# Performance work log

Hardware: AMD Instinct MI355X
Metric: run time of the kernel (lower is better)

Reference implementation:

```python
"""Hybrid bidirectional diffusion / flow-matching backbone over latent tokens with a context prefix.

Inputs:
  x      (BATCH, SEQ, D_MODEL)      noisy latent tokens, flattened grid, row = t // GRID_W, col = t % GRID_W
  c      (BATCH, D_MODEL)           per-sample conditioning (timestep + pooled condition)
  ctx    (BATCH, CTX_LEN, D_MODEL)  context tokens (un-noised prefix, no positions)
  c_ctx  (D_MODEL,)                 learned modulation vector for context tokens
  plus per-layer parameters (stacked per mixer type).
Layer i uses mixer (i mod 3): 0 = Fourier token mixing, 1 = bidirectional mLSTM, 2 = grouped-query
attention with 2-D axial rotary positions. Each layer: RMSNorm -> adaLN shift/scale -> mixer branch
(gated by SiLU path) -> out projection -> adaLN-gated residual add. Output: final RMSNorm of the
latent stream, shape (BATCH, SEQ, D_MODEL).
"""
import functools
import jax, jax.numpy as jnp
from jax import lax

D_MODEL = 2048
BATCH = 16
SEQ = 2048
DEPTH = 4

GRID_W = 64
CTX_LEN = 256
N_MIXERS = 3
EPS = 1e-6

F_GROUPS = 4
M_HEADS = 8
M_DQK = D_MODEL // (2 * M_HEADS)
M_DV = D_MODEL // M_HEADS
M_QK = M_HEADS * M_DQK
M_V = M_HEADS * M_DV
M_CHUNK = 64
M_IN = 2 * M_QK + 3 * M_V + 4 * M_HEADS
A_HEADS = 16
A_KV = 4
A_HD = 128
A_GROUP = A_HEADS // A_KV
A_Q = A_HEADS * A_HD
A_KVW = A_KV * A_HD
A_IN = 2 * A_Q + 2 * A_KVW
A_BLOCK = 128
A_ROT_AXIS = A_HD // 2
ROPE_THETA = 10000.0

N_FNET = (DEPTH + 2) // 3
N_MLSTM = (DEPTH + 1) // 3
N_ATTN = DEPTH // 3


def _rmsnorm(x, g):
    x32 = x.astype(jnp.float32)
    y = x32 * lax.rsqrt(jnp.mean(x32 * x32, axis=-1, keepdims=True) + EPS)
    return (y * g.astype(jnp.float32)).astype(x.dtype)


def _fourier_mix(h):
    B, T, D = h.shape
    hg = h.astype(jnp.float32).reshape(B, T, F_GROUPS, D // F_GROUPS)
    y = jnp.fft.fft2(hg, axes=(1, 3), norm='ortho').real
    return y.reshape(B, T, D).astype(h.dtype)


def _fnet_branch(h, w_gate, w_out):
    return (_fourier_mix(h) * jax.nn.silu(h @ w_gate)) @ w_out


def _mlstm_chunk(carry, xs, emit):
    C, n, m = carry
    q, k, v, ig, lf = xs
    L = lf.shape[-1]
    b = jnp.cumsum(lf, axis=-1)
    b_end = b[..., -1]
    g = b_end[..., None] - b + ig
    m_new = jnp.maximum(b_end + m, jnp.max(g, axis=-1))
    w = jnp.exp(g - m_new[..., None])
    decay = jnp.exp(b_end + m - m_new)
    C_new = decay[..., None, None] * C + jnp.einsum('bhsd,bhse->bhde', k * w[..., None], v)
    n_new = decay[..., None] * n + jnp.einsum('bhs,bhsd->bhd', w, k)
    if not emit:
        return (C_new, n_new, m_new), None
    order = jnp.tril(jnp.ones((L, L), dtype=bool))
    dmat = jnp.where(order, b[..., :, None] - b[..., None, :] + ig[..., None, :], -jnp.inf)
    inter = b + m[..., None]
    m_t = jnp.maximum(inter, jnp.max(dmat, axis=-1))
    s = jnp.einsum('bhtd,bhsd->bhts', q, k) * jnp.exp(dmat - m_t[..., None])
    a = jnp.exp(inter - m_t)
    num = a[..., None] * jnp.einsum('bhtd,bhde->bhte', q, C) + jnp.einsum('bhts,bhse->bhte', s, v)
    den = a * jnp.einsum('bhtd,bhd->bht', q, n) + jnp.sum(s, axis=-1)
    h = num / jnp.maximum(jnp.abs(den), jnp.exp(-m_t))[..., None]
    return (C_new, n_new, m_new), h


def _mlstm_scan(q, k, v, ig, lf, state, emit):
    B, NH, T, _ = q.shape
    nc = T // M_CHUNK

    def to_chunks(a):
        a = a.reshape(a.shape[:2] + (nc, M_CHUNK) + a.shape[3:])
        return jnp.moveaxis(a, 2, 0)

    xs = (to_chunks(q), to_chunks(k), to_chunks(v), to_chunks(ig), to_chunks(lf))
    state, h = lax.scan(functools.partial(_mlstm_chunk, emit=emit), state, xs)
    if emit:
        h = jnp.moveaxis(h, 0, 2).reshape(B, NH, T, M_DV)
    return state, h


def _mlstm_bidir(q, k, v, ig_f, lf_f, ig_b, lf_b, st_f, st_b, emit):
    st_f, h_f = _mlstm_scan(q, k, v, ig_f, lf_f, st_f, emit)
    flip = lambda a: jnp.flip(a, axis=2)
    st_b, h_b = _mlstm_scan(flip(q), flip(k), flip(v), flip(ig_b), flip(lf_b), st_b, emit)
    h = (h_f + flip(h_b)) if emit else None
    return st_f, st_b, h


def _mlstm_branch(h_lat, h_ctx, w_in, b_gate, hn, w_out, ctx_out):
    f32 = jnp.float32
    idx = [M_QK, 2 * M_QK, 2 * M_QK + M_V, 2 * M_QK + 2 * M_V, 2 * M_QK + 2 * M_V + 4 * M_HEADS]

    def project(h):
        B, T, _ = h.shape
        q, k, v, o, g, z = jnp.split(h @ w_in, idx, axis=-1)
        heads = lambda a, d: a.reshape(B, T, M_HEADS, d).transpose(0, 2, 1, 3).astype(f32)
        q = heads(q, M_DQK) * (M_DQK ** -0.5)
        k = heads(k, M_DQK)
        v = heads(v, M_DV)
        g = (g.astype(f32) + b_gate.astype(f32)).reshape(B, T, 4, M_HEADS).transpose(2, 0, 3, 1)
        ig_f, fg_f, ig_b, fg_b = g[0], g[1], g[2], g[3]
        scan_in = (q, k, v, ig_f, jax.nn.log_sigmoid(fg_f), ig_b, jax.nn.log_sigmoid(fg_b))
        return scan_in, o, z

    def finish(h, o, z):
        B, _, T, _ = h.shape
        h = h.transpose(0, 2, 1, 3)
        y = jax.nn.sigmoid(o.astype(f32)).reshape(B, T, M_HEADS, M_DV) * h
        y = _rmsnorm(y, hn.reshape(M_HEADS, M_DV)).reshape(B, T, M_V).astype(z.dtype)
        return (y * jax.nn.silu(z)) @ w_out

    B = h_ctx.shape[0]
    zero = (jnp.zeros((B, M_HEADS, M_DQK, M_DV), f32), jnp.zeros((B, M_HEADS, M_DQK), f32),
            jnp.zeros((B, M_HEADS), f32))
    ctx_in, o_c, z_c = project(h_ctx)
    st_f, st_b, h_c = _mlstm_bidir(*ctx_in, zero, zero, emit=ctx_out)
    lat_in, o_x, z_x = project(h_lat)
    _, _, h_x = _mlstm_bidir(*lat_in, st_f, st_b, emit=True)
    y_lat = finish(h_x, o_x, z_x)
    y_ctx = finish(h_c, o_c, z_c) if ctx_out else None
    return y_lat, y_ctx


def _rope_tables(T):
    rows = T // GRID_W
    r = jnp.repeat(jnp.arange(rows), GRID_W).astype(jnp.float32)
    col = jnp.tile(jnp.arange(GRID_W), rows).astype(jnp.float32)
    freqs = ROPE_THETA ** (-jnp.arange(0, A_ROT_AXIS, 2, dtype=jnp.float32) / A_ROT_AXIS)
    ang = jnp.concatenate([r[:, None] * freqs, col[:, None] * freqs], axis=-1)
    return jnp.cos(ang), jnp.sin(ang)


def _rope(x, cos, sin):
    x32 = x.astype(jnp.float32).reshape(x.shape[:-1] + (A_HD // 2, 2))
    x0, x1 = x32[..., 0], x32[..., 1]
    c = cos[None, :, None, :]
    s = sin[None, :, None, :]
    out = jnp.stack([x0 * c - x1 * s, x0 * s + x1 * c], axis=-1).reshape(x.shape)
    return out.astype(x.dtype)


def _attend(q, k, v):
    B, Tq = q.shape[:2]
    nb = Tq // A_BLOCK
    qb = jnp.moveaxis(q.reshape((B, nb, A_BLOCK) + q.shape[2:]), 1, 0)

    def one(qblk):
        s = jnp.einsum('bqkgd,bskd->bkgqs', qblk, k).astype(jnp.float32) * (A_HD ** -0.5)
        p = jax.nn.softmax(s, axis=-1).astype(v.dtype)
        return jnp.einsum('bkgqs,bskd->bqkgd', p, v)

    o = lax.map(one, qb)
    return jnp.moveaxis(o, 0, 1).reshape(B, Tq, A_Q)


def _attn_branch(h_lat, h_ctx, w_in, qn, kn, w_out, ctx_out):
    def project(h):
        B, T, _ = h.shape
        q, k, v, z = jnp.split(h @ w_in, [A_Q, A_Q + A_KVW, A_Q + 2 * A_KVW], axis=-1)
        q = _rmsnorm(q.reshape(B, T, A_HEADS, A_HD), qn)
        k = _rmsnorm(k.reshape(B, T, A_KV, A_HD), kn)
        v = v.reshape(B, T, A_KV, A_HD)
        return q, k, v, z

    group = lambda q: q.reshape(q.shape[:2] + (A_KV, A_GROUP, A_HD))
    qc, kc, vc, zc = project(h_ctx)
    qx, kx, vx, zx = project(h_lat)
    cos, sin = _rope_tables(h_lat.shape[1])
    qx = _rope(qx, cos, sin)
    kx = _rope(kx, cos, sin)
    k_all = jnp.concatenate([kx, kc], axis=1)
    v_all = jnp.concatenate([vx, vc], axis=1)
    y_lat = (_attend(group(qx), k_all, v_all) * jax.nn.silu(zx)) @ w_out
    y_ctx = ((_attend(group(qc), kc, vc) * jax.nn.silu(zc)) @ w_out) if ctx_out else None
    return y_lat, y_ctx


def setup_inputs(seed: int = 0) -> dict:
    key = jax.random.key(seed)
    ks = jax.random.split(key, 20)
    D = D_MODEL
    nrm = lambda k, shape, s: jax.random.normal(k, shape, jnp.float32) * s
    f_bias = jnp.linspace(3.0, 6.0, M_HEADS, dtype=jnp.float32)
    base = jnp.stack([jnp.zeros_like(f_bias), f_bias, jnp.zeros_like(f_bias), f_bias])
    b_gate = (base[None] + nrm(ks[11], (N_MLSTM, 4, M_HEADS), 0.1)).reshape(N_MLSTM, 4 * M_HEADS)
    return {
        'x': nrm(ks[0], (BATCH, SEQ, D), 1.0),
        'c': nrm(ks[1], (BATCH, D), 1.0),
        'ctx': nrm(ks[2], (BATCH, CTX_LEN, D), 1.0),
        'c_ctx': nrm(ks[3], (D,), 1.0),
        'ada_w': nrm(ks[4], (DEPTH, D, 3 * D), 0.5 * D ** -0.5),
        'ada_b': nrm(ks[5], (DEPTH, 3 * D), 0.01),
        'norm_g': 1.0 + nrm(ks[6], (DEPTH, D), 0.02),
        'fnet_w_gate': nrm(ks[7], (N_FNET, D, D), D ** -0.5),
        'fnet_w_out': nrm(ks[8], (N_FNET, D, D), D ** -0.5),
        'mlstm_w_in': nrm(ks[9], (N_MLSTM, D, M_IN), D ** -0.5),
        'mlstm_b_gate': b_gate,
        'mlstm_hn': 1.0 + nrm(ks[12], (N_MLSTM, M_V), 0.02),
        'mlstm_w_out': nrm(ks[13], (N_MLSTM, M_V, D), M_V ** -0.5),
        'attn_w_in': nrm(ks[14], (N_ATTN, D, A_IN), D ** -0.5),
        'attn_qn': 1.0 + nrm(ks[15], (N_ATTN, A_HD), 0.02),
        'attn_kn': 1.0 + nrm(ks[16], (N_ATTN, A_HD), 0.02),
        'attn_w_out': nrm(ks[17], (N_ATTN, A_Q, D), A_Q ** -0.5),
        'final_g': 1.0 + nrm(ks[18], (D,), 0.02),
    }


def reference(x, c, ctx, c_ctx, ada_w, ada_b, norm_g, fnet_w_gate, fnet_w_out, mlstm_w_in,
              mlstm_b_gate, mlstm_hn, mlstm_w_out, attn_w_in, attn_qn, attn_kn, attn_w_out, final_g):
    sc = jax.nn.silu(c)
    sc_ctx = jax.nn.silu(c_ctx)
    for i in range(DEPTH):
        kind = i % N_MIXERS
        j = i // N_MIXERS
        ctx_out = i != DEPTH - 1
        shift, scale, gate = jnp.split(sc @ ada_w[i] + ada_b[i], 3, axis=-1)
        hx = _rmsnorm(x, norm_g[i]) * (1.0 + scale[:, None]) + shift[:, None]
        hc = None
        if ctx_out or kind != 0:
            shift_c, scale_c, gate_c = jnp.split(sc_ctx @ ada_w[i] + ada_b[i], 3, axis=-1)
            hc = _rmsnorm(ctx, norm_g[i]) * (1.0 + scale_c) + shift_c
        if kind == 0:
            y_x = _fnet_branch(hx, fnet_w_gate[j], fnet_w_out[j])
            y_c = _fnet_branch(hc, fnet_w_gate[j], fnet_w_out[j]) if ctx_out else None
        elif kind == 1:
            y_x, y_c = _mlstm_branch(hx, hc, mlstm_w_in[j], mlstm_b_gate[j], mlstm_hn[j],
                                     mlstm_w_out[j], ctx_out)
        else:
            y_x, y_c = _attn_branch(hx, hc, attn_w_in[j], attn_qn[j], attn_kn[j],
                                    attn_w_out[j], ctx_out)
        x = x + gate[:, None] * y_x
        if ctx_out:
            ctx = ctx + gate_c * y_c
    return _rmsnorm(x, final_g)
```

## Files before the change

### kernel.hip

```cpp
#include <hip/hip_runtime.h>
#include <hip/hip_cooperative_groups.h>
#include <cstdio>
#include <cstdint>
namespace cg = cooperative_groups;

#define LAS __attribute__((address_space(3)))
#define DI __device__ __forceinline__
typedef unsigned short bf16_t;
typedef short bf16x8 __attribute__((ext_vector_type(8)));
typedef short s16x4 __attribute__((ext_vector_type(4)));
typedef float f32x2 __attribute__((ext_vector_type(2)));
typedef float f32x4 __attribute__((ext_vector_type(4)));
typedef float f32x16 __attribute__((ext_vector_type(16)));
typedef unsigned u32x2 __attribute__((ext_vector_type(2)));
typedef unsigned u32x4 __attribute__((ext_vector_type(4)));
typedef __bf16 bf16v2 __attribute__((ext_vector_type(2)));

constexpr int DM = 2048, NB = 16, TL = 2048, TC = 256, TB = TL + TC, NTOK = NB * TB;
constexpr int NWAVES = 8, NTHREADS = 512;
constexpr float EPS = 1e-6f;
constexpr int MOD_LD = 3 * DM;
constexpr int M_WA_ROWS = 6400, M_WB_ROWS = 3072;
constexpr size_t MiB = 1u << 20;
constexpr size_t WS_SCR_ = 301 * MiB;
constexpr size_t WS_MOD = 0;
constexpr size_t MOD_BYTES = (size_t)4 * 17 * MOD_LD * 4;
constexpr size_t WS_BAR = 1792 * 1024, ZERO_BYTES = 2 * MiB;
constexpr size_t WS_MODI = WS_SCR_ + 700 * MiB, MODI_BYTES = (size_t)4 * 17 * MOD_LD * 8;
constexpr float MODI_SCALE = 1073741824.f, MODI_INV = 9.313225746154785e-10f;
constexpr size_t WS_WFG = 2 * MiB, WS_WFO = 18 * MiB, WS_WMA = 34 * MiB, WS_WMB = 59 * MiB, WS_WMO = 71 * MiB, WS_WAI = 79 * MiB, WS_WAO = 99 * MiB;
constexpr size_t WS_DC = 107 * MiB, WS_DT = 108 * MiB, WS_DT2 = 124 * MiB, WS_CTXS = 125 * MiB, WS_H = 157 * MiB, WS_SCR = 301 * MiB;
constexpr size_t WS_END = 1024 * MiB;
constexpr size_t F_G = 0, F_PQX = 144 * MiB, F_PQC = 400 * MiB, F_A1 = 432 * MiB, F_NYQ = 496 * MiB;
constexpr size_t M_Q = 0, M_K = 72 * MiB, M_KVT = 144 * MiB, M_G32 = 360 * MiB, M_HF = 365 * MiB, M_HB = 509 * MiB, M_SO = 0, M_SZ = 144 * MiB;
constexpr size_t A_Q = 0, A_K = 144 * MiB, A_V = 180 * MiB, A_SZ = 216 * MiB;
static_assert(WS_SCR + M_HB + 144 * MiB <= WS_END, "ws map");
constexpr int LDS_BYTES = 147456 + 1024;

DI unsigned pk2(float a, float b) { f32x2 v = {a, b}; return __builtin_bit_cast(unsigned, __builtin_convertvector(v, bf16v2)); }
DI float bf_lo(unsigned w) { return __uint_as_float(w << 16); }
DI float bf_hi(unsigned w) { return __uint_as_float(w & 0xffff0000u); }
DI float wave_sum(float v) {
#pragma unroll
    for (int o = 1; o < 64; o <<= 1) v += __shfl_xor(v, o);
    return v;
}
DI int otid(int wv) { int t; asm volatile("v_mbcnt_lo_u32_b32 %0, -1, 0\n\tv_mbcnt_hi_u32_b32 %0, -1, %0" : "=v"(t)); return wv * 64 + t; }
DI float siluf(float x) { return x / (1.f + __expf(-x)); }
DI float sigmf(float x) { return 1.f / (1.f + __expf(-x)); }
DI void st_bf16x8(bf16_t* p, f32x4 a, f32x4 b) { u32x4 w = {pk2(a[0], a[1]), pk2(a[2], a[3]), pk2(b[0], b[1]), pk2(b[2], b[3])}; *(u32x4*)p = w; }
DI void ld_bf16x8(const bf16_t* p, f32x4& a, f32x4& b) { const u32x4 w = *(const u32x4*)p; a = (f32x4){bf_lo(w.x), bf_hi(w.x), bf_lo(w.y), bf_hi(w.y)}; b = (f32x4){bf_lo(w.z), bf_hi(w.z), bf_lo(w.w), bf_hi(w.w)}; }

DI f32x4 ldmod4(const long long* p) { return (f32x4){(float)p[0] * MODI_INV, (float)p[1] * MODI_INV, (float)p[2] * MODI_INV, (float)p[3] * MODI_INV}; }

struct Args { const float* in[18]; float* out; unsigned char* ws; int ph_lo, ph_hi; };

#define XB_TMO      128
#define XB_XCNT(j)  (256  + 64 * (j))
#define XB_XSUB(j)  (1280 + 64 * (j))
#define XB_XGEN(j)  (2304 + 64 * (j))
#define XB_TOP      3328
#define XB_TOPGEN   3392
#define XCD_BAR_WORDS 3456
#define XB_SPIN_CAP (1u << 18)

__device__ __forceinline__ unsigned xb_ld(unsigned* p)              { return __hip_atomic_load(p, __ATOMIC_RELAXED, __HIP_MEMORY_SCOPE_AGENT); }
__device__ __forceinline__ unsigned xb_add(unsigned* p, unsigned v) { return __hip_atomic_fetch_add(p, v, __ATOMIC_RELAXED, __HIP_MEMORY_SCOPE_AGENT); }
__device__ __forceinline__ unsigned xb_xcc_id() { return (unsigned)__builtin_amdgcn_s_getreg((3 << 11) | 20) & 0xFu; }
#define XB_SPIN(cond, bar) do { unsigned _sp = 0; while (cond) { __builtin_amdgcn_s_sleep(1); \
    if ((++_sp & 255u) == 0u) { if (xb_ld(&(bar)[XB_TMO])) break; if (_sp > XB_SPIN_CAP) { atomicAdd(&(bar)[XB_TMO], 1u); break; } } } } while (0)

struct XcdBarrier {
    unsigned* bar; unsigned x;
    volatile LAS unsigned* st;
};

__device__ __forceinline__ XcdBarrier xcd_barrier_post(unsigned* bar, volatile LAS unsigned* st, int wv) {
    XcdBarrier b; b.bar = bar; b.x = xb_xcc_id(); b.st = st;
    if (otid(wv) == 0) (void)xb_add(&bar[XB_XCNT(b.x)], 1u);
    return b;
}
__device__ __forceinline__ void xcd_barrier_complete(unsigned* bar, unsigned x, unsigned& nloc, unsigned& nx) {
    const unsigned G = gridDim.x * gridDim.y * gridDim.z;
    unsigned sum, cnt, mine, sp = 0u;
    for (;;) {
        sum = 0u; cnt = 0u; mine = 0u;
#pragma unroll
        for (unsigned j = 0; j < 16; ++j) { const unsigned c = xb_ld(&bar[XB_XCNT(j)]); sum += c; cnt += (c > 0u) ? 1u : 0u; mine = (j == x) ? c : mine; }
        if (sum == G) break;
        __builtin_amdgcn_s_sleep(1);
// ... 341 lines not shown
    DI void init(const bf16_t* DT_, const bf16_t* PQ_, int ld, int Kd, int coff, int nMt_) { DT = DT_ + coff; PQ = PQ_ + coff; nMt = nMt_; lda = ld; ldb = ld; K = Kd; total = NB * nMt_ * 8; }
    DI pg8::Unit unit(int idx) const {
        const int mt = idx % nMt, nt = (idx / nMt) % 8, b = idx / (nMt * 8);
        pg8::Unit u; u.a = (const char*)(DT + (size_t)mt * 256 * lda); u.b = (const char*)(PQ + ((size_t)b * DM + nt * 256) * ldb); u.i0 = b; u.i1 = mt; u.i2 = nt; return u;
    }
};

DI void resid_store(const Args& A, int layer, int pm, int row_l, int col, const float* modl, f32x4 v0, f32x4 v1) {
    const int b = pm / 9, tt = pm % 9;
    const float* gp = modl + (size_t)(tt < 8 ? b : 16) * MOD_LD + 2 * DM + col;
    const f32x4 g0 = *(const f32x4*)gp, g1 = *(const f32x4*)(gp + 4);
    bf16_t* XB = (bf16_t*)A.out;
    const size_t roff = ((size_t)pm * 256 + row_l) * DM + col;
    f32x4 x0, x1;
    if (layer == 0) {
        const float* src = (tt < 8) ? A.in[0] + ((size_t)b * TL + tt * 256 + row_l) * DM + col : A.in[2] + ((size_t)b * TC + row_l) * DM + col;
        x0 = *(const f32x4*)src; x1 = *(const f32x4*)(src + 4);
    } else ld_bf16x8(XB + roff, x0, x1);
    x0 = x0 + g0 * v0; x1 = x1 + g1 * v1;
    if (layer == 3) { float* dst = (float*)(A.ws + WS_SCR + F_PQX) + ((size_t)b * TL + tt * 256 + row_l) * DM + col; *(f32x4*)dst = x0; *(f32x4*)(dst + 4) = x1; }
    else st_bf16x8(XB + roff, x0, x1);
}

DI void fnet_layer(const Args& A, LAS unsigned char* lds, const XcdBarrier& gbar, int layer, int j, bool latonly, int wv) {
    unsigned char* ws = A.ws;
    const bf16_t* H = (const bf16_t*)(ws + WS_H); bf16_t* U = (bf16_t*)(ws + WS_H);
    bf16_t* Gt = (bf16_t*)(ws + WS_SCR + F_G); bf16_t* PQX = (bf16_t*)(ws + WS_SCR + F_PQX); bf16_t* PQC = (bf16_t*)(ws + WS_SCR + F_PQC);
    norm_phase(A, layer, latonly, wv);
    xcd_barrier(gbar, wv);
    {
        DescPlain D; D.init(H, (const bf16_t*)(ws + WS_WFG) + (size_t)j * DM * DM, 8, latonly);
        auto E = [=](const pg8::Unit& u, int row_l, int col_l, f32x4 v0, f32x4 v1) {
            f32x4 a, b;
#pragma unroll
            for (int q = 0; q < 4; ++q) { a[q] = siluf(v0[q]); b[q] = siluf(v1[q]); }
            st_bf16x8(Gt + ((size_t)u.i0 * 256 + row_l) * DM + u.i1 * 256 + col_l, a, b);
        };
        pg8::gemm_phase(lds, D, E, wv);
    }
    {
        DescChan D; D.init((const bf16_t*)(ws + WS_DC), H, latonly);
        auto E = [=](const pg8::Unit& u, int row_l, int col_l, f32x4 v0, f32x4 v1) {
            const int b = u.i0 >> 2, g = u.i0 & 3, mt = u.i1, half = mt >> 1, ch = g * 512 + (mt & 1) * 256 + row_l;
            bf16_t* dst = (u.i2 < 8) ? PQX + ((size_t)b * DM + ch) * 4096 + half * 2048 + u.i2 * 256 + col_l
                                     : PQC + ((size_t)b * DM + ch) * 512 + half * 256 + col_l;
            st_bf16x8(dst, v0, v1);
        };
        pg8::gemm_phase(lds, D, E, wv);
    }
    xcd_barrier(gbar, wv);
    bf16_t* A1 = (bf16_t*)(ws + WS_SCR + F_A1); float* NYQ = (float*)(ws + WS_SCR + F_NYQ);
    {
        const int tid = otid(wv), lane = tid & 63;
        for (int rr = blockIdx.x * NWAVES + wv; rr < NB * DM; rr += gridDim.x * NWAVES) {
            const bf16_t* pr = PQX + (size_t)rr * 4096; float acc = 0.f;
#pragma unroll
            for (int q = 0; q < 4; ++q) { f32x4 a, b; ld_bf16x8(pr + (q * 64 + lane) * 8, a, b); acc += (a[0] - a[1]) + (a[2] - a[3]) + (b[0] - b[1]) + (b[2] - b[3]); }
            acc = wave_sum(acc);
            if (lane == 0) NYQ[rr] = acc * 0.022097086912079608f;
        }
    }
    {
        DescT D; D.init((const bf16_t*)(ws + WS_DT), PQX, 4096, 2048, 0, 4);
        auto E = [=](const pg8::Unit& u, int row_l, int col_l, f32x4 v0, f32x4 v1) {
            st_bf16x8(A1 + ((size_t)u.i0 * 1024 + u.i1 * 256 + row_l) * DM + u.i2 * 256 + col_l, v0, v1);
        };
        pg8::gemm_phase(lds, D, E, wv);
    }
    xcd_barrier(gbar, wv);
    {
        DescT D; D.init((const bf16_t*)(ws + WS_DT), PQX, 4096, 2048, 2048, 4);
        auto E = [=](const pg8::Unit& u, int row_l, int col_l, f32x4 v0, f32x4 v1) {
            const int k = u.i1 * 256 + row_l, col = u.i2 * 256 + col_l;
            f32x4 a0, a1; ld_bf16x8(A1 + ((size_t)u.i0 * 1024 + k) * DM + col, a0, a1);
            const size_t off = ((size_t)u.i0 * TB + k) * DM + col;
            f32x4 g0, g1; ld_bf16x8(Gt + off, g0, g1);
            st_bf16x8(U + off, (a0 + v0) * g0, (a1 + v1) * g1);
            const size_t off2 = ((size_t)u.i0 * TB + (k == 0 ? 1024 : TL - k)) * DM + col;
            ld_bf16x8(Gt + off2, g0, g1);
            if (k == 0) { const float* nq = NYQ + (size_t)u.i0 * DM + col; a0 = *(const f32x4*)nq; a1 = *(const f32x4*)(nq + 4); v0 = (f32x4){0.f, 0.f, 0.f, 0.f}; v1 = v0; }
            st_bf16x8(U + off2, (a0 - v0) * g0, (a1 - v1) * g1);
        };
        pg8::gemm_phase(lds, D, E, wv);
    }
    if (!latonly) {
        DescT D; D.init((const bf16_t*)(ws + WS_DT2), PQC, 512, 512, 0, 1);
        auto E = [=](const pg8::Unit& u, int row_l, int col_l, f32x4 v0, f32x4 v1) {
            const size_t off = ((size_t)u.i0 * TB + TL + row_l) * DM + u.i2 * 256 + col_l;
            f32x4 g0, g1; ld_bf16x8(Gt + off, g0, g1);
            st_bf16x8(U + off, v0 * g0, v1 * g1);
        };
        pg8::gemm_phase(lds, D, E, wv);
    }
    xcd_barrier(gbar, wv);
    {
        DescPlain D; D.init(U, (const bf16_t*)(ws + WS_WFO) + (size_t)j * DM * DM, 8, latonly);
        const float* modl = (const float*)(ws + WS_MOD) + (size_t)layer * 17 * MOD_LD;
        auto E = [=](const pg8::Unit& u, int row_l, int col_l, f32x4 v0, f32x4 v1) { resid_store(A, layer, u.i0, row_l, u.i1 * 256 + col_l, modl, v0, v1); };
        pg8::gemm_phase(lds, D, E, wv);
    }
    xcd_barrier(gbar, wv);
}


namespace att {
constexpr int D = 128, NW = 8, QBLK = 32, KVBLK = 64;
constexpr float SCALE = 0.088388347648318440f;
constexpr float THR = 8.f;
constexpr int LDQ = 2048, LDK = 512;
constexpr size_t SHM_V = KVBLK * D * 2, SHM_K = KVBLK * D * 2;
typedef float f32x8 __attribute__((ext_vector_type(8)));
#define KSWZ(row, colB) ((row) * 256 + ((colB) ^ (((row) & 7) << 4)))
// ... 203 lines not shown
            if (pn < 8) st_bf16x8(Q + row * 2048 + pn * 256 + col_l, v0, v1);
            else if (pn < 10) st_bf16x8(Kb + row * 512 + (pn - 8) * 256 + col_l, v0, v1);
            else if (pn < 12) st_bf16x8(Vb + row * 512 + (pn - 10) * 256 + col_l, v0, v1);
            else { f32x4 a, b;
#pragma unroll
                for (int q = 0; q < 4; ++q) { a[q] = siluf(v0[q]); b[q] = siluf(v1[q]); }
                st_bf16x8(SZ + row * 2048 + (pn - 12) * 256 + col_l, a, b); }
        };
        pg8::gemm_phase(lds, D, E, wv);
    }
    xcd_barrier(gbar, wv);
    qknorm_phase(A, lds, wv);
    xcd_barrier(gbar, wv);
    {
        const int G = gridDim.x, c = blockIdx.x;
        for (long L = c; L < 2048; L += G) {
            const int u = pg8::xcd_remap((int)L, 2048);
            const int b = u / 128, rem = u % 128, kvh = rem / 32, g = (rem / 8) % 4, qb = rem % 8, h = kvh * 4 + g;
            const size_t qoff = ((size_t)b * TB + qb * 256) * 2048 + h * 128, koff = ((size_t)b * TB) * 512 + kvh * 128;
            att::attn_dense_body(Q + qoff, Kb + koff, Vb + koff, SZ + qoff, U + qoff, TB, lds_gen, wv);
        }
        for (int u = c; u < 256; u += G) {
            const int b = u / 16, h = u % 16, kvh = h / 4;
            const size_t qoff = ((size_t)b * TB + TL) * 2048 + h * 128, koff = ((size_t)b * TB + TL) * 512 + kvh * 128;
            att::attn_dense_body(Q + qoff, Kb + koff, Vb + koff, SZ + qoff, U + qoff, TC, lds_gen, wv);
        }
    }
    xcd_barrier(gbar, wv);
    {
        DescPlain D; D.init(U, (const bf16_t*)(ws + WS_WAO), 8, false);
        const float* modl = (const float*)(ws + WS_MOD) + (size_t)layer * 17 * MOD_LD;
        auto E = [=](const pg8::Unit& u, int row_l, int col_l, f32x4 v0, f32x4 v1) { resid_store(A, layer, u.i0, row_l, u.i1 * 256 + col_l, modl, v0, v1); };
        pg8::gemm_phase(lds, D, E, wv);
    }
    xcd_barrier(gbar, wv);
}


struct DescM1 {
    const bf16_t* H; const bf16_t* WA; const bf16_t* WB; int lda, ldb, K, total;
    DI void init(const bf16_t* H_, const bf16_t* WA_, const bf16_t* WB_) { H = H_; WA = WA_; WB = WB_; lda = DM; ldb = DM; K = DM; total = 144 * 9 + 12 * 144; }
    DI pg8::Unit unit(int idx) const {
        pg8::Unit u;
        if (idx < 1296) { const int nig = 72, gid = idx / nig, pm = gid * 8 + (idx % nig) % 8, pn = (idx % nig) / 8;
            u.a = (const char*)(H + (size_t)pm * 256 * DM); u.b = (const char*)(WA + (size_t)pn * 256 * DM); u.i0 = pm; u.i1 = pn; u.i2 = 0; }
        else { const int j = idx - 1296, mt = j % 12, nt = j / 12;
            u.a = (const char*)(WB + (size_t)mt * 256 * DM); u.b = (const char*)(H + (size_t)nt * 256 * DM); u.i0 = mt; u.i1 = nt; u.i2 = 1; }
        return u;
    }
};
namespace ml {
#define MFMA32(a, b, c) __builtin_amdgcn_mfma_f32_32x32x16_bf16((a), (b), (c), 0, 0, 0)
#define LFENCE() asm volatile("s_waitcnt lgkmcnt(0)" ::: "memory")
DI int crow(int reg, int h) { return (reg & 3) + 8 * (reg >> 2) + 4 * h; }
DI bf16x8 ldperm(const bf16_t* p) { const s16x4 lo = *(const s16x4*)p, hi = *(const s16x4*)(p + 8); return __builtin_shufflevector(lo, hi, 0, 1, 2, 3, 4, 5, 6, 7); }
DI bf16x8 pack_step(const f32x16& x, int s) { u32x4 p = {pk2(x[8 * s], x[8 * s + 1]), pk2(x[8 * s + 2], x[8 * s + 3]), pk2(x[8 * s + 4], x[8 * s + 5]), pk2(x[8 * s + 6], x[8 * s + 7])}; return __builtin_bit_cast(bf16x8, p); }
DI float bfs(short h) { return __uint_as_float(((unsigned)(unsigned short)h) << 16); }

constexpr int SC_Q = 0, SC_K = 16384, SC_KT = 32768, SC_BUF = 49152, SC_WAVE = 2 * SC_BUF, SC_WAVE_BYTES = 6144;
DI bf16x8 ldsfrag(const LAS unsigned char* buf, unsigned o) { const s16x4 lo = *(const LAS s16x4*)(buf + o), hi = *(const LAS s16x4*)(buf + (o ^ 16u)); return __builtin_shufflevector(lo, hi, 0, 1, 2, 3, 4, 5, 6, 7); }
DI void scan_phase(const Args& A, LAS unsigned char* lds, int wv) {
    const int wave = wv;
    LAS float* wl = (LAS float*)(lds + SC_WAVE + wave * SC_WAVE_BYTES);
    LAS unsigned char* hst = lds + SC_WAVE + wave * SC_WAVE_BYTES + 2048;
    unsigned char* ws = A.ws;
    const bf16_t* Qg = (const bf16_t*)(ws + WS_SCR + M_Q); const bf16_t* Kg = (const bf16_t*)(ws + WS_SCR + M_K); const bf16_t* KVT = (const bf16_t*)(ws + WS_SCR + M_KVT);
    const float* G32 = (const float*)(ws + WS_SCR + M_G32); const float* bg = A.in[10];
#define SC_POS0(j) (dir == 0 ? ((j) < 4 ? TL + 64 * (j) : 64 * ((j) - 4)) : ((j) < 4 ? TL + 64 * (3 - (j)) : 64 * (35 - (j))))
#define SC_DMA(bufi, p0) do { const int tj_ = otid(wv); _Pragma("unroll") for (int i_ = 0; i_ < 2; ++i_) { const int sl_ = i_ * 512 + tj_; \
        { const int row_ = sl_ >> 4, c_ = (sl_ & 15) ^ (row_ & 15); const size_t go_ = (size_t)((p0) + row_) * 1024 + c_ * 8; \
          __builtin_amdgcn_global_load_lds((const unsigned*)(Qu + go_), (LAS unsigned*)(lds + (bufi) * SC_BUF + SC_Q + i_ * 8192 + wave * 1024), 16, 0, 0); \
          __builtin_amdgcn_global_load_lds((const unsigned*)(Ku + go_), (LAS unsigned*)(lds + (bufi) * SC_BUF + SC_K + i_ * 8192 + wave * 1024), 16, 0, 0); } \
        { const int d_ = sl_ >> 3, c_ = (sl_ & 7) ^ ((d_ >> 1) & 7); \
          __builtin_amdgcn_global_load_lds((const unsigned*)(KTu + (size_t)d_ * TB + (p0) + c_ * 8), (LAS unsigned*)(lds + (bufi) * SC_BUF + SC_KT + i_ * 8192 + wave * 1024), 16, 0, 0); } } } while (0)
    for (int item = blockIdx.x; item < 256; item += gridDim.x) {
        const int dir = item & 1, h = (item >> 1) & 7, b = item >> 4, e0 = wave * 32;
        const bf16_t* Qu = Qg + (size_t)b * TB * 1024 + h * 128;
        const bf16_t* Ku = Kg + (size_t)b * TB * 1024 + h * 128;
        const bf16_t* KTu = KVT + ((size_t)b * 3072 + h * 128) * TB;
        const bf16_t* VTu = KVT + ((size_t)b * 3072 + 1024 + h * 256 + e0) * TB;
        bf16_t* Hout = (bf16_t*)(ws + WS_SCR + (dir ? M_HB : M_HF)) + (size_t)b * TB * DM + h * 256 + e0;
        const float big = bg[(dir * 2) * 8 + h], bfg = bg[(dir * 2 + 1) * 8 + h];
        f32x16 cacc[4];
#pragma unroll
        for (int d = 0; d < 4; ++d)
#pragma unroll
            for (int i = 0; i < 16; ++i) cacc[d][i] = 0.f;
        float m = 0.f;
        { const int l0 = otid(wv) & 63; wl[384 + l0] = 0.f; wl[448 + l0] = 0.f; }
        LFENCE();
        SC_DMA(0, SC_POS0(0));
        float ig_n, fg_n;
        { const int l0 = otid(wv) & 63; const float* gp = G32 + (size_t)(b * TB + SC_POS0(0) + (dir ? 63 - l0 : l0)) * 32 + (dir * 2) * 8 + h; ig_n = gp[0]; fg_n = gp[8]; }
        for (int j = 0; j < 36; ++j) {
            const int pos0 = SC_POS0(j);
            const LAS unsigned char* Qb = lds + (j & 1) * SC_BUF + SC_Q; const LAS unsigned char* Kb = lds + (j & 1) * SC_BUF + SC_K; const LAS unsigned char* KTb = lds + (j & 1) * SC_BUF + SC_KT;
            asm volatile("s_waitcnt vmcnt(0)" ::: "memory"); __builtin_amdgcn_s_barrier(); asm volatile("" ::: "memory");
            if (j + 1 < 36) SC_DMA((j + 1) & 1, SC_POS0(j + 1));
            const int lj = otid(wv) & 63, rj = lj & 31, h4 = (lj >> 5) * 4;
            LAS float* wh = wl + h4; LAS float* wr = wl + rj; LAS unsigned char* hb = hst + h4 * 64 + rj * 2;
            const unsigned xr = rj & 15, xd = (rj >> 1) & 7;
            const unsigned qro = (unsigned)rj * 256u + 2u * h4;
            const unsigned kro = (unsigned)rj * 128u + 2u * h4;
            const bf16_t* VTp = VTu + (size_t)rj * TB + pos0 + h4;
            bf16x8 vf[4];
#pragma unroll
            for (int kk = 0; kk < 4; ++kk) vf[kk] = ldperm(VTp + 16 * kk);
            float decay, m_new;
            {
                const int s = dir ? 63 - lj : lj;
                const float ig = ig_n + big, fg = fg_n + bfg;
                if (j + 1 < 36) { const float* gp = G32 + (size_t)(b * TB + SC_POS0(j + 1) + s) * 32 + (dir * 2) * 8 + h; ig_n = gp[0]; fg_n = gp[8]; }
                const float lf = fminf(fg, 0.f) - log1pf(__expf(-fabsf(fg)));
                float bs = lf;
#pragma unroll
                for (int o = 1; o < 64; o <<= 1) { const float t = __shfl_up(bs, o); if (lj >= o) bs += t; }
                const float uu = ig - bs;
                float pmx = uu;
#pragma unroll
                for (int o = 1; o < 64; o <<= 1) { const float t = __shfl_up(pmx, o); if (lj >= o) pmx = fmaxf(pmx, t); }
                pmx = fmaxf(pmx, m);
                const float b_end = __shfl(bs, 63), pm_last = __shfl(pmx, 63);
                LAS float* ws_ = wl + s;
                ws_[0] = uu * 1.4426950408889634f; ws_[64] = pmx * 1.4426950408889634f; ws_[128] = __expf(m - pmx); ws_[192] = __expf(-(bs + pmx)); ws_[256] = __expf(uu - pm_last);
                decay = __expf(m - pm_last); m_new = b_end + pm_last;
            }
            LFENCE();
            const int sbase = dir ? 63 - h4 : h4, sgn = dir ? -1 : 1;
#pragma unroll
            for (int tb = 0; tb < 2; ++tb) {
                __builtin_amdgcn_sched_barrier(0);
                const unsigned qo = qro + tb * 8192u;
                f32x16 ha;
#pragma unroll
                for (int i = 0; i < 16; ++i) ha[i] = 0.f;
                float qnv = 0.f;
#pragma unroll
                for (int kk = 0; kk < 8; ++kk) {
                    const bf16x8 qa = ldsfrag(Qb, qo + (((2u * kk) ^ xr) << 4));
                    ha = MFMA32(qa, pack_step(cacc[kk >> 1], kk & 1), ha);
                    const f32x4 n0 = *(const LAS f32x4*)(wh + 384 + 16 * kk), n1 = *(const LAS f32x4*)(wh + 384 + 16 * kk + 8);
#pragma unroll
                    for (int jj = 0; jj < 4; ++jj) qnv += bfs(qa[jj]) * n0[jj] + bfs(qa[4 + jj]) * n1[jj];
                }
                qnv += __shfl_xor(qnv, 32);
#pragma unroll
                for (int g = 0; g < 4; ++g) { const f32x4 av = *(const LAS f32x4*)(wh + 128 + 32 * tb + 8 * g);
#pragma unroll
                    for (int q = 0; q < 4; ++q) ha[4 * g + q] *= av[q]; }
                const float pmt = wr[64 + 32 * tb];
                const int tp = dir ? (63 - 32 * tb) - rj : 32 * tb + rj;
                float ds = 0.f;
#pragma unroll
                for (int sb = 0; sb < 2; ++sb) {
                    __builtin_amdgcn_sched_barrier(0);
                    if (sb != tb && (dir ? sb < tb : sb > tb)) continue;
                    const unsigned ko = qro + sb * 8192u;
                    f32x16 st;
#pragma unroll
                    for (int i = 0; i < 16; ++i) st[i] = 0.f;
#pragma unroll
                    for (int kk = 0; kk < 8; ++kk) { const unsigned c = ((2u * kk) ^ xr) << 4; st = MFMA32(ldsfrag(Kb, ko + c), ldsfrag(Qb, qo + c), st); }
#pragma unroll
                    for (int g = 0; g < 4; ++g) { const f32x4 uv = *(const LAS f32x4*)(wh + 32 * sb + 8 * g);
#pragma unroll
                        for (int q = 0; q < 4; ++q) {
                            const int sc = 32 * sb + q + 8 * g;
                            const int sp = sbase + sgn * sc;
                            st[4 * g + q] *= __builtin_amdgcn_exp2f((sp <= tp) ? uv[q] - pmt : -1e30f);
                            ds += st[4 * g + q];
                        } }
                    ha = MFMA32(pack_step(st, 0), vf[2 * sb], ha);
                    ha = MFMA32(pack_step(st, 1), vf[2 * sb + 1], ha);
                }
                ds += __shfl_xor(ds, 32);
                {
                    const float den = wr[128 + 32 * tb] * qnv + ds;
                    const float rd = 1.0f / fmaxf(fabsf(den), wr[192 + 32 * tb]);
                    if (h4 == 0) wr[320 + 32 * tb] = rd;
                }
                LFENCE();
#pragma unroll
                for (int g = 0; g < 4; ++g) { const f32x4 rv = *(const LAS f32x4*)(wh + 320 + 32 * tb + 8 * g);
#pragma unroll
                    for (int q = 0; q < 4; ++q) { const int tc = 32 * tb + q + 8 * g;
                        *(LAS unsigned short*)(hb + tc * 64) = (unsigned short)(pk2(ha[4 * g + q] * rv[q], 0.f) & 0xffffu); } }
            }
            LFENCE();
            {
                bf16_t* hp = Hout + (size_t)(pos0 + lj) * DM;
                const LAS unsigned char* hrow = hst + lj * 64;
#pragma unroll
                for (int q = 0; q < 4; ++q) *(u32x4*)(hp + 8 * q) = *(const LAS u32x4*)(hrow + 16 * q);
            }
            __builtin_amdgcn_sched_barrier(0);
#pragma unroll
            for (int db = 0; db < 4; ++db) {
                if (db == 2) __builtin_amdgcn_sched_barrier(0);
#pragma unroll
                for (int i = 0; i < 16; ++i) cacc[db][i] *= decay;
                const unsigned to = kro + db * 4096u;
                float nadd = 0.f;
#pragma unroll
                for (int kk = 0; kk < 4; ++kk) {
                    const bf16x8 kv = ldsfrag(KTb, to + (((2u * kk) ^ xd) << 4));
                    const f32x4 w0 = *(const LAS f32x4*)(wh + 256 + 16 * kk), w1 = *(const LAS f32x4*)(wh + 256 + 16 * kk + 8);
                    float f[8];
#pragma unroll
                    for (int jj = 0; jj < 4; ++jj) { f[jj] = bfs(kv[jj]) * w0[jj]; f[4 + jj] = bfs(kv[4 + jj]) * w1[jj]; }
#pragma unroll
                    for (int jj = 0; jj < 8; ++jj) nadd += f[jj];
                    u32x4 p = {pk2(f[0], f[1]), pk2(f[2], f[3]), pk2(f[4], f[5]), pk2(f[6], f[7])};
                    cacc[db] = MFMA32(__builtin_bit_cast(bf16x8, p), vf[kk], cacc[db]);
                }
                nadd += __shfl_xor(nadd, 32);
                if (h4 == 0) wr[384 + 32 * db] = decay * wr[384 + 32 * db] + nadd;
            }
            LFENCE();
            m = m_new;
        }
        asm volatile("s_waitcnt vmcnt(0)" ::: "memory"); __builtin_amdgcn_s_barrier();
    }
#undef SC_DMA
#undef SC_POS0
}
#undef MFMA32
#undef LFENCE
}

DI void mlstm_finish_phase(const Args& A, int wv) {
    const int tid = otid(wv), lane = tid & 63, wave = tid >> 6, G = gridDim.x;
    unsigned char* ws = A.ws;
    const bf16_t* HF = (const bf16_t*)(ws + WS_SCR + M_HF); const bf16_t* HB = (const bf16_t*)(ws + WS_SCR + M_HB);
    const bf16_t* SO = (const bf16_t*)(ws + WS_SCR + M_SO); const bf16_t* SZ = (const bf16_t*)(ws + WS_SCR + M_SZ);
    bf16_t* U = (bf16_t*)(ws + WS_H); const float* hn = A.in[11];
    const int sub = lane >> 5, e0 = (lane & 31) * 8;
    const long NIT = (long)NTOK * 8;
    for (long it0 = ((long)blockIdx.x * NWAVES + wave) * 4 + sub; it0 < NIT; it0 += (long)G * NWAVES * 4) {
        f32x4 f0[2], f1[2], b0[2], b1[2], o0[2], o1[2], z0[2], z1[2];
#pragma unroll
        for (int k = 0; k < 2; ++k) { const long it = it0 + 2 * k; const size_t off = (size_t)(it >> 3) * DM + (int)(it & 7) * 256 + e0;
            ld_bf16x8(HF + off, f0[k], f1[k]); ld_bf16x8(HB + off, b0[k], b1[k]); ld_bf16x8(SO + off, o0[k], o1[k]); ld_bf16x8(SZ + off, z0[k], z1[k]); }
#pragma unroll
        for (int k = 0; k < 2; ++k) { const long it = it0 + 2 * k; const size_t off = (size_t)(it >> 3) * DM + (int)(it & 7) * 256 + e0;
            f32x4 y0 = o0[k] * (f0[k] + b0[k]), y1 = o1[k] * (f1[k] + b1[k]);
            float ss = 0.f;
#pragma unroll
            for (int q = 0; q < 4; ++q) ss += y0[q] * y0[q] + y1[q] * y1[q];
            ss += __shfl_xor(ss, 1); ss += __shfl_xor(ss, 2); ss += __shfl_xor(ss, 4); ss += __shfl_xor(ss, 8); ss += __shfl_xor(ss, 16);
            const float rs = 1.0f / sqrtf(ss * (1.f / 256.f) + EPS);
            const float* hp = hn + (int)(it & 7) * 256 + e0;
            const f32x4 h0 = *(const f32x4*)hp, h1 = *(const f32x4*)(hp + 4);
            st_bf16x8(U + off, y0 * rs * h0 * z0[k], y1 * rs * h1 * z1[k]); }
    }
}

DI void mlstm_layer(const Args& A, LAS unsigned char* lds, const XcdBarrier& gbar, int layer, int wv) {
    unsigned char* ws = A.ws;
    const bf16_t* H = (const bf16_t*)(ws + WS_H); bf16_t* U = (bf16_t*)(ws + WS_H);
    bf16_t* Q = (bf16_t*)(ws + WS_SCR + M_Q); bf16_t* Kb = (bf16_t*)(ws + WS_SCR + M_K); bf16_t* KVT = (bf16_t*)(ws + WS_SCR + M_KVT);
    float* G32 = (float*)(ws + WS_SCR + M_G32); bf16_t* SO = (bf16_t*)(ws + WS_SCR + M_SO); bf16_t* SZ = (bf16_t*)(ws + WS_SCR + M_SZ);
    norm_phase(A, layer, false, wv);
    xcd_barrier(gbar, wv);
    {
        DescM1 D; D.init(H, (const bf16_t*)(ws + WS_WMA), (const bf16_t*)(ws + WS_WMB));
        auto E = [=](const pg8::Unit& u, int row_l, int col_l, f32x4 v0, f32x4 v1) {
            if (u.i2 == 0) {
                const size_t row = (size_t)u.i0 * 256 + row_l; const int pn = u.i1;
                if (pn < 4) st_bf16x8(Q + row * 1024 + pn * 256 + col_l, v0 * 0.088388347648318440f, v1 * 0.088388347648318440f);
                else if (pn < 8) st_bf16x8(Kb + row * 1024 + (pn - 4) * 256 + col_l, v0, v1);
                else if (col_l < 32) { *(f32x4*)(G32 + row * 32 + col_l) = v0; *(f32x4*)(G32 + row * 32 + col_l + 4) = v1; }
            } else {
                const int bb = u.i1 / 9, s0 = (u.i1 % 9) * 256;
                st_bf16x8(KVT + ((size_t)bb * 3072 + u.i0 * 256 + row_l) * TB + s0 + col_l, v0, v1);
            }
        };
        pg8::gemm_phase(lds, D, E, wv);
    }
    xcd_barrier(gbar, wv);
    ml::scan_phase(A, lds, wv);
    xcd_barrier(gbar, wv);
    {
        DescPlain D; D.init(H, (const bf16_t*)(ws + WS_WMA) + (size_t)2304 * DM, 16, false);
        auto E = [=](const pg8::Unit& u, int row_l, int col_l, f32x4 v0, f32x4 v1) {
            const size_t row = (size_t)u.i0 * 256 + row_l; const int pn = u.i1; f32x4 a, b;
            if (pn < 8) {
#pragma unroll
                for (int q = 0; q < 4; ++q) { a[q] = sigmf(v0[q]); b[q] = sigmf(v1[q]); }
                st_bf16x8(SO + row * DM + pn * 256 + col_l, a, b);
            } else {
#pragma unroll
                for (int q = 0; q < 4; ++q) { a[q] = siluf(v0[q]); b[q] = siluf(v1[q]); }
                st_bf16x8(SZ + row * DM + (pn - 8) * 256 + col_l, a, b);
            }
        };
        pg8::gemm_phase(lds, D, E, wv);
    }
    xcd_barrier(gbar, wv);
    mlstm_finish_phase(A, wv);
    xcd_barrier(gbar, wv);
    {
        DescPlain D; D.init(U, (const bf16_t*)(ws + WS_WMO), 8, false);
        const float* modl = (const float*)(ws + WS_MOD) + (size_t)layer * 17 * MOD_LD;
        auto E = [=](const pg8::Unit& u, int row_l, int col_l, f32x4 v0, f32x4 v1) { resid_store(A, layer, u.i0, row_l, u.i1 * 256 + col_l, modl, v0, v1); };
        pg8::gemm_phase(lds, D, E, wv);
    }
    xcd_barrier(gbar, wv);
}

__global__ void __launch_bounds__(NTHREADS, 2) fwd_megakernel(Args A) {
    extern __shared__ __attribute__((aligned(16))) unsigned char lds_raw[];
    LAS unsigned char* lds = (LAS unsigned char*)lds_raw;
    cg::grid_group grid = cg::this_grid();
    const int wv = __builtin_amdgcn_readfirstlane(threadIdx.x >> 6);
    volatile LAS unsigned* bst = (volatile LAS unsigned*)(lds + 147456);
    if (otid(wv) < 2) bst[otid(wv)] = 0u;
    __syncthreads();
    const XcdBarrier gbar = xcd_barrier_post((unsigned*)(A.ws + WS_BAR), bst, wv);
    prep_phase(A, lds, wv);
    grid.sync();
    {
        const long long* mi = (const long long*)(A.ws + WS_MODI); float* mf = (float*)(A.ws + WS_MOD);
        for (int i = blockIdx.x * NTHREADS + otid(wv); i < 4 * 17 * MOD_LD; i += gridDim.x * NTHREADS) mf[i] = (float)mi[i] * MODI_INV;
    }
    xcd_barrier(gbar, wv);
    fnet_layer(A, lds, gbar, 0, 0, false, wv);
    mlstm_layer(A, lds, gbar, 1, wv);
    attn_layer(A, lds, (char*)lds_raw, gbar, 2, wv);
    fnet_layer(A, lds, gbar, 3, 1, true, wv);
    final_norm_phase(A, (const float*)(A.ws + WS_SCR + F_PQX), wv);
}

extern "C" void kernel_launch(void* const* d_in, const int* in_sizes, int n_in, void* d_out, int out_size, void* d_ws, size_t ws_size, hipStream_t stream) {
    static int grid = 0;
    if (grid == 0) {
        if (n_in != 18 || ws_size < WS_END) { fprintf(stderr, "kernel_launch: unexpected n_in %d / ws_size %zu (need %zu)\n", n_in, ws_size, (size_t)WS_END); grid = -1; return; }
        int dev = 0, cus = 0, per_cu = 0;
        hipGetDevice(&dev);
        hipDeviceGetAttribute(&cus, hipDeviceAttributeMultiprocessorCount, dev);
        if (hipFuncSetAttribute((const void*)fwd_megakernel, hipFuncAttributeMaxDynamicSharedMemorySize, LDS_BYTES) != hipSuccess) { fprintf(stderr, "kernel_launch: hipFuncSetAttribute failed\n"); grid = -1; return; }
        if (hipOccupancyMaxActiveBlocksPerMultiprocessor(&per_cu, (const void*)fwd_megakernel, NTHREADS, LDS_BYTES) != hipSuccess || per_cu < 1) { fprintf(stderr, "kernel_launch: occupancy query failed (%d)\n", per_cu); per_cu = 1; }
        (void)hipGetLastError();
        grid = cus * per_cu;
        fprintf(stderr, "kernel_launch: grid %d (cus %d x %d)\n", grid, cus, per_cu);
    }
    if (grid < 0) return;
    (void)hipMemsetAsync((char*)d_ws + WS_MOD, 0, ZERO_BYTES, stream);
    (void)hipMemsetAsync((char*)d_ws + WS_MODI, 0, MODI_BYTES, stream);
    Args a{};
    for (int i = 0; i < 18; ++i) a.in[i] = (const float*)d_in[i];
    a.out = (float*)d_out; a.ws = (unsigned char*)d_ws; a.ph_lo = 0; a.ph_hi = 100;
    void* args[] = {&a};
    hipError_t e = hipLaunchCooperativeKernel((const void*)fwd_megakernel, dim3(grid), dim3(NTHREADS), args, LDS_BYTES, stream);
    if (e != hipSuccess) fprintf(stderr, "kernel_launch: cooperative launch failed: %s (grid %d)\n", hipGetErrorString(e), grid);
}
```

Before: 6.951 ms.

## Use bf16 dot2 for mLSTM normalizer sums and prescale V by gate weights

Inside the mLSTM chunk scan, the per-step weight vector and normalizer state are now also kept as packed bf16 pairs in an enlarged per-wave LDS area. The q·n and k·w reductions use v_dot2c_f32_bf16 on those pairs, replacing per-element float unpack and multiply. The gate weights are folded into the V fragment once per step instead of scaling K inside every db loop before the MFMA. Separately, the Nyquist row-sum loop in the FNet layer now handles four rows per wave with all loads issued up front to increase memory-level parallelism. The cost is extra LDS (which may affect occupancy) and reduced precision, since the normalizer state and the weights are rounded to bf16.

New measurement: 6.931 ms. Within noise of the previous version (-0.3%).

```diff
diff --git a/kernel.hip b/kernel.hip
--- a/kernel.hip
+++ b/kernel.hip
@@ -35,7 +35,7 @@
 constexpr size_t M_Q = 0, M_K = 72 * MiB, M_KVT = 144 * MiB, M_G32 = 360 * MiB, M_HF = 365 * MiB, M_HB = 509 * MiB, M_SO = 0, M_SZ = 144 * MiB;
 constexpr size_t A_Q = 0, A_K = 144 * MiB, A_V = 180 * MiB, A_SZ = 216 * MiB;
 static_assert(WS_SCR + M_HB + 144 * MiB <= WS_END, "ws map");
-constexpr int LDS_BYTES = 147456 + 1024;
+constexpr int LDS_BYTES = 152576 + 1024;
 
 DI unsigned pk2(float a, float b) { f32x2 v = {a, b}; return __builtin_bit_cast(unsigned, __builtin_convertvector(v, bf16v2)); }
 DI float bf_lo(unsigned w) { return __uint_as_float(w << 16); }
@@ -483,12 +483,18 @@
     bf16_t* A1 = (bf16_t*)(ws + WS_SCR + F_A1); float* NYQ = (float*)(ws + WS_SCR + F_NYQ);
     {
         const int tid = otid(wv), lane = tid & 63;
-        for (int rr = blockIdx.x * NWAVES + wv; rr < NB * DM; rr += gridDim.x * NWAVES) {
-            const bf16_t* pr = PQX + (size_t)rr * 4096; float acc = 0.f;
-#pragma unroll
-            for (int q = 0; q < 4; ++q) { f32x4 a, b; ld_bf16x8(pr + (q * 64 + lane) * 8, a, b); acc += (a[0] - a[1]) + (a[2] - a[3]) + (b[0] - b[1]) + (b[2] - b[3]); }
-            acc = wave_sum(acc);
-            if (lane == 0) NYQ[rr] = acc * 0.022097086912079608f;
+        for (int rr0 = (blockIdx.x * NWAVES + wv) * 4; rr0 < NB * DM; rr0 += gridDim.x * NWAVES * 4) {
+            u32x4 raw[4][4];
+#pragma unroll
+            for (int k = 0; k < 4; ++k)
+#pragma unroll
+                for (int q = 0; q < 4; ++q) raw[k][q] = *(const u32x4*)(PQX + (size_t)(rr0 + k) * 4096 + (q * 64 + lane) * 8);
+#pragma unroll
+            for (int k = 0; k < 4; ++k) { float acc = 0.f;
+#pragma unroll
+                for (int q = 0; q < 4; ++q) { const u32x4 w = raw[k][q]; acc += (bf_lo(w.x) - bf_hi(w.x)) + (bf_lo(w.y) - bf_hi(w.y)) + (bf_lo(w.z) - bf_hi(w.z)) + (bf_lo(w.w) - bf_hi(w.w)); }
+                acc = wave_sum(acc);
+                if (lane == 0) NYQ[rr0 + k] = acc * 0.022097086912079608f; }
         }
     }
     {
@@ -798,17 +804,21 @@
 namespace ml {
 #define MFMA32(a, b, c) __builtin_amdgcn_mfma_f32_32x32x16_bf16((a), (b), (c), 0, 0, 0)
 #define LFENCE() asm volatile("s_waitcnt lgkmcnt(0)" ::: "memory")
+DI float dot2_bf16(unsigned a, unsigned b, float c) { asm("v_dot2c_f32_bf16 %0, %1, %2" : "+v"(c) : "v"(a), "v"(b)); return c; }
+#define DOT2(a, b, c) dot2_bf16((a), (b), (c))
 DI int crow(int reg, int h) { return (reg & 3) + 8 * (reg >> 2) + 4 * h; }
 DI bf16x8 ldperm(const bf16_t* p) { const s16x4 lo = *(const s16x4*)p, hi = *(const s16x4*)(p + 8); return __builtin_shufflevector(lo, hi, 0, 1, 2, 3, 4, 5, 6, 7); }
 DI bf16x8 pack_step(const f32x16& x, int s) { u32x4 p = {pk2(x[8 * s], x[8 * s + 1]), pk2(x[8 * s + 2], x[8 * s + 3]), pk2(x[8 * s + 4], x[8 * s + 5]), pk2(x[8 * s + 6], x[8 * s + 7])}; return __builtin_bit_cast(bf16x8, p); }
 DI float bfs(short h) { return __uint_as_float(((unsigned)(unsigned short)h) << 16); }
 
-constexpr int SC_Q = 0, SC_K = 16384, SC_KT = 32768, SC_BUF = 49152, SC_WAVE = 2 * SC_BUF, SC_WAVE_BYTES = 6144;
+constexpr int SC_Q = 0, SC_K = 16384, SC_KT = 32768, SC_BUF = 49152, SC_WAVE = 2 * SC_BUF, SC_WAVE_BYTES = 6656;
 DI bf16x8 ldsfrag(const LAS unsigned char* buf, unsigned o) { const s16x4 lo = *(const LAS s16x4*)(buf + o), hi = *(const LAS s16x4*)(buf + (o ^ 16u)); return __builtin_shufflevector(lo, hi, 0, 1, 2, 3, 4, 5, 6, 7); }
 DI void scan_phase(const Args& A, LAS unsigned char* lds, int wv) {
     const int wave = wv;
     LAS float* wl = (LAS float*)(lds + SC_WAVE + wave * SC_WAVE_BYTES);
-    LAS unsigned char* hst = lds + SC_WAVE + wave * SC_WAVE_BYTES + 2048;
+    LAS unsigned* nbp = (LAS unsigned*)(lds + SC_WAVE + wave * SC_WAVE_BYTES + 2048);
+    LAS unsigned* wbp = nbp + 64;
+    LAS unsigned char* hst = lds + SC_WAVE + wave * SC_WAVE_BYTES + 2560;
     unsigned char* ws = A.ws;
     const bf16_t* Qg = (const bf16_t*)(ws + WS_SCR + M_Q); const bf16_t* Kg = (const bf16_t*)(ws + WS_SCR + M_K); const bf16_t* KVT = (const bf16_t*)(ws + WS_SCR + M_KVT);
     const float* G32 = (const float*)(ws + WS_SCR + M_G32); const float* bg = A.in[10];
@@ -833,7 +843,7 @@
 #pragma unroll
             for (int i = 0; i < 16; ++i) cacc[d][i] = 0.f;
         float m = 0.f;
-        { const int l0 = otid(wv) & 63; wl[384 + l0] = 0.f; wl[448 + l0] = 0.f; }
+        { const int l0 = otid(wv) & 63; wl[384 + l0] = 0.f; wl[448 + l0] = 0.f; nbp[l0] = 0u; }
         LFENCE();
         SC_DMA(0, SC_POS0(0));
         float ig_n, fg_n;
@@ -845,6 +855,7 @@
             if (j + 1 < 36) SC_DMA((j + 1) & 1, SC_POS0(j + 1));
             const int lj = otid(wv) & 63, rj = lj & 31, h4 = (lj >> 5) * 4;
             LAS float* wh = wl + h4; LAS float* wr = wl + rj; LAS unsigned char* hb = hst + h4 * 64 + rj * 2;
+            const LAS unsigned* nbh = nbp + (h4 >> 1); const LAS unsigned* wbh = wbp + (h4 >> 1);
             const unsigned xr = rj & 15, xd = (rj >> 1) & 7;
             const unsigned qro = (unsigned)rj * 256u + 2u * h4;
             const unsigned kro = (unsigned)rj * 128u + 2u * h4;
@@ -869,6 +880,7 @@
                 const float b_end = __shfl(bs, 63), pm_last = __shfl(pmx, 63);
                 LAS float* ws_ = wl + s;
                 ws_[0] = uu * 1.4426950408889634f; ws_[64] = pmx * 1.4426950408889634f; ws_[128] = __expf(m - pmx); ws_[192] = __expf(-(bs + pmx)); ws_[256] = __expf(uu - pm_last);
+                { const float wv_ = __expf(uu - pm_last), wp_ = __shfl_xor(wv_, 1); if ((s & 1) == 0) wbp[s >> 1] = pk2(wv_, wp_); }
                 decay = __expf(m - pm_last); m_new = b_end + pm_last;
             }
             LFENCE();
@@ -885,9 +897,8 @@
                 for (int kk = 0; kk < 8; ++kk) {
                     const bf16x8 qa = ldsfrag(Qb, qo + (((2u * kk) ^ xr) << 4));
                     ha = MFMA32(qa, pack_step(cacc[kk >> 1], kk & 1), ha);
-                    const f32x4 n0 = *(const LAS f32x4*)(wh + 384 + 16 * kk), n1 = *(const LAS f32x4*)(wh + 384 + 16 * kk + 8);
-#pragma unroll
-                    for (int jj = 0; jj < 4; ++jj) qnv += bfs(qa[jj]) * n0[jj] + bfs(qa[4 + jj]) * n1[jj];
+                    { const u32x2 nb0 = *(const LAS u32x2*)(nbh + 8 * kk), nb1 = *(const LAS u32x2*)(nbh + 8 * kk + 4); const u32x4 qw = __builtin_bit_cast(u32x4, qa);
+                      qnv = DOT2(qw.x, nb0.x, qnv); qnv = DOT2(qw.y, nb0.y, qnv); qnv = DOT2(qw.z, nb1.x, qnv); qnv = DOT2(qw.w, nb1.y, qnv); }
                 }
                 qnv += __shfl_xor(qnv, 32);
 #pragma unroll
@@ -940,6 +951,14 @@
                 for (int q = 0; q < 4; ++q) *(u32x4*)(hp + 8 * q) = *(const LAS u32x4*)(hrow + 16 * q);
             }
             __builtin_amdgcn_sched_barrier(0);
+            bf16x8 vfw[4];
+#pragma unroll
+            for (int kk = 0; kk < 4; ++kk) {
+                const f32x4 w0 = *(const LAS f32x4*)(wh + 256 + 16 * kk), w1 = *(const LAS f32x4*)(wh + 256 + 16 * kk + 8);
+                u32x4 p = {pk2(bfs(vf[kk][0]) * w0[0], bfs(vf[kk][1]) * w0[1]), pk2(bfs(vf[kk][2]) * w0[2], bfs(vf[kk][3]) * w0[3]),
+                           pk2(bfs(vf[kk][4]) * w1[0], bfs(vf[kk][5]) * w1[1]), pk2(bfs(vf[kk][6]) * w1[2], bfs(vf[kk][7]) * w1[3])};
+                vfw[kk] = __builtin_bit_cast(bf16x8, p);
+            }
 #pragma unroll
             for (int db = 0; db < 4; ++db) {
                 if (db == 2) __builtin_amdgcn_sched_barrier(0);
@@ -950,17 +969,13 @@
 #pragma unroll
                 for (int kk = 0; kk < 4; ++kk) {
                     const bf16x8 kv = ldsfrag(KTb, to + (((2u * kk) ^ xd) << 4));
-                    const f32x4 w0 = *(const LAS f32x4*)(wh + 256 + 16 * kk), w1 = *(const LAS f32x4*)(wh + 256 + 16 * kk + 8);
-                    float f[8];
-#pragma unroll
-                    for (int jj = 0; jj < 4; ++jj) { f[jj] = bfs(kv[jj]) * w0[jj]; f[4 + jj] = bfs(kv[4 + jj]) * w1[jj]; }
-#pragma unroll
-                    for (int jj = 0; jj < 8; ++jj) nadd += f[jj];
-                    u32x4 p = {pk2(f[0], f[1]), pk2(f[2], f[3]), pk2(f[4], f[5]), pk2(f[6], f[7])};
-                    cacc[db] = MFMA32(__builtin_bit_cast(bf16x8, p), vf[kk], cacc[db]);
+                    const u32x2 wq0 = *(const LAS u32x2*)(wbh + 8 * kk), wq1 = *(const LAS u32x2*)(wbh + 8 * kk + 4); const u32x4 kw = __builtin_bit_cast(u32x4, kv);
+                    nadd = DOT2(kw.x, wq0.x, nadd); nadd = DOT2(kw.y, wq0.y, nadd); nadd = DOT2(kw.z, wq1.x, nadd); nadd = DOT2(kw.w, wq1.y, nadd);
+                    cacc[db] = MFMA32(kv, vfw[kk], cacc[db]);
                 }
                 nadd += __shfl_xor(nadd, 32);
-                if (h4 == 0) wr[384 + 32 * db] = decay * wr[384 + 32 * db] + nadd;
+                const float nnew = decay * wr[384 + 32 * db] + nadd, npart = __shfl_xor(nnew, 1);
+                if (h4 == 0) { wr[384 + 32 * db] = nnew; if ((rj & 1) == 0) nbp[(32 * db + rj) >> 1] = pk2(nnew, npart); }
             }
             LFENCE();
             m = m_new;
@@ -972,6 +987,7 @@
 }
 #undef MFMA32
 #undef LFENCE
+#undef DOT2
 }
 
 DI void mlstm_finish_phase(const Args& A, int wv) {
@@ -1059,7 +1075,7 @@
     LAS unsigned char* lds = (LAS unsigned char*)lds_raw;
     cg::grid_group grid = cg::this_grid();
     const int wv = __builtin_amdgcn_readfirstlane(threadIdx.x >> 6);
-    volatile LAS unsigned* bst = (volatile LAS unsigned*)(lds + 147456);
+    volatile LAS unsigned* bst = (volatile LAS unsigned*)(lds + 152576);
     if (otid(wv) < 2) bst[otid(wv)] = 0u;
     __syncthreads();
     const XcdBarrier gbar = xcd_barrier_post((unsigned*)(A.ws + WS_BAR), bst, wv);
```
